# Kernel tuning notes

Measured on AMD Instinct MI355X. Metric: run time of the kernel, lower is better.

The kernel has to match this reference:

```python
"""One inference step of a 4-layer hybrid decoder trunk (RWKV-7 time mixing || chunked causal gMLP spatial gating).

Each layer: h -> RMSNorm -> ONE combined input projection whose columns are partitioned into
  RWKV-7 branch : r, k, v (D_R each), decay low-rank down (R_W), in-context-rate low-rank down (R_A)
                  [these columns pass through a learned width-2 token shift], SiLU gate (D_R)
  SGU branch    : u, v (D_G each), SiLU gate (D_G)
  merge gates   : gate_a, gate_b (D_MODEL each)
RWKV-7 branch: wkv7 per-token recurrence S_t = S_{t-1}(diag(w_t) - kk_t (kk_t*a_t)^T) + v_t k_t^T, y_t = S_t r_t,
  per-head group norm + bonus term, times SiLU gate, projected to D_MODEL.
SGU branch: u * (W_s LN(v) + b) with W_s a lower-triangular 128x128 position-mixing matrix per channel group
  applied inside 128-aligned chunks, times SiLU gate, projected to D_MODEL.
Merge: sigmoid(gate_a)*A + sigmoid(gate_b)*B, then one output projection, residual add. Final RMSNorm.

Inputs:
  x_prompt    (BATCH, SEQ, D_MODEL)      new sequences, positions 0..SEQ-1
  x_sample    (DEC_BATCH, DEC_SEQ, D_MODEL) new tokens at positions PAST_LEN..PAST_LEN+DEC_SEQ-1
  state_wkv   (DEPTH, DEC_BATCH, H_R, HEAD, HEAD)  RWKV-7 matrix state (value x key) per layer
  state_shift (DEPTH, DEC_BATCH, 1, D_SHIFT)       last pre-shift row of the token-shifted projection columns
  + weights (stacked over DEPTH).
Output tuple:
  y_prompt          (BATCH, SEQ, D_MODEL)
  y_sample          (DEC_BATCH, DEC_SEQ, D_MODEL)
  new_wkv_prompt    (DEPTH, BATCH, H_R, HEAD, HEAD)
  new_shift_prompt  (DEPTH, BATCH, 1, D_SHIFT)
  new_wkv_sample    (DEPTH, DEC_BATCH, H_R, HEAD, HEAD)
  new_shift_sample  (DEPTH, DEC_BATCH, 1, D_SHIFT)
  new_chunk_v_sample(DEPTH, DEC_BATCH, DEC_SEQ, D_G)  normalised SGU v rows of the new chunk
"""
import jax, jax.numpy as jnp
from jax import lax

D_MODEL = 2048
BATCH = 4
SEQ = 2048
DEPTH = 4
DEC_BATCH = 128
DEC_SEQ = 8

HEAD = 64
D_R = D_MODEL // 2
H_R = D_R // HEAD
R_W = 64
R_A = 64
D_SHIFT = 3 * D_R + R_W + R_A
CHUNK = 128
D_G = D_MODEL // 2
N_GROUPS = 8
GW = D_G // N_GROUPS
N_IN = D_SHIFT + D_R + 3 * D_G + 2 * D_MODEL
RMS_EPS = 1e-6
LN_EPS = 1e-5
GN_EPS = 64e-5


def rms_norm(x, g):
    xf = x.astype(jnp.float32)
    y = xf * lax.rsqrt(jnp.mean(xf * xf, axis=-1, keepdims=True) + RMS_EPS)
    return (y * g).astype(x.dtype)


def layer_norm(x, g, b):
    xf = x.astype(jnp.float32)
    mu = jnp.mean(xf, axis=-1, keepdims=True)
    var = jnp.mean(jnp.square(xf - mu), axis=-1, keepdims=True)
    return ((xf - mu) * lax.rsqrt(var + LN_EPS) * g + b).astype(x.dtype)


def wkv7_scan(S0, r, w, k, v, a, b):
    """Per-token RWKV-7 recurrence. r,w,k,v,a,b: (B,T,H,HEAD) f32; S0: (B,H,HEAD_v,HEAD_k)."""
    def step(S, inp):
        r_t, w_t, k_t, v_t, a_t, b_t = inp
        Sa = jnp.einsum('bhvk,bhk->bhv', S, a_t)
        S = S * w_t[:, :, None, :] + Sa[..., None] * b_t[:, :, None, :] + v_t[..., None] * k_t[:, :, None, :]
        y = jnp.einsum('bhvk,bhk->bhv', S, r_t)
        return S, y
    xs = tuple(jnp.swapaxes(t, 0, 1) for t in (r, w, k, v, a, b))
    S, ys = lax.scan(step, S0, xs)
    return S, jnp.swapaxes(ys, 0, 1)


def chunk_spatial_mix(vn, sgu_w, sgu_b):
    """Causal chunked position mixing. vn: (B,T,D_G); chunks of CHUNK start at multiples of CHUNK.
    T is either a multiple of CHUNK (prompt) or < CHUNK (first rows of a new chunk, sample)."""
    Bn, T, _ = vn.shape
    L = CHUNK if T % CHUNK == 0 else T
    C = T // L
    vr = vn.reshape(Bn, C, L, N_GROUPS, GW)
    mask = jnp.tril(jnp.ones((L, L), vn.dtype))
    Wm = sgu_w[:, :L, :L] * mask
    s = jnp.einsum('gts,bcsgd->bctgd', Wm, vr) + jnp.transpose(sgu_b[:, :L])[None, None, :, :, None]
    return s.reshape(Bn, T, D_G)


def mixer_layer(h, shift_prev, S0, norm_g, w_in, shift_mu, w0, w2, a0, a2, k_k, k_a, r_k,
                lnx_g, lnx_b, sgu_ln_g, sgu_ln_b, sgu_w, sgu_b, w_proj_a, w_proj_b, w_out):
    Bn, T, _ = h.shape
    xn = rms_norm(h, norm_g)
    z = xn @ w_in
    zs = z[..., :D_SHIFT]
    zs_prev = jnp.concatenate([shift_prev.astype(z.dtype), zs[:, :-1]], axis=1)
    zs_mix = zs + (zs_prev - zs) * shift_mu
    new_shift = zs[:, -1:]
    r, k, v, wd, ad = jnp.split(zs_mix, [D_R, 2 * D_R, 3 * D_R, 3 * D_R + R_W], axis=-1)
    g_r, u, vg, g_g, gate_a, gate_b = jnp.split(
        z[..., D_SHIFT:], [D_R, D_R + D_G, D_R + 2 * D_G, D_R + 3 * D_G, D_R + 3 * D_G + D_MODEL], axis=-1)

    f32 = jnp.float32
    r, k, v, wd, ad = (t.astype(f32) for t in (r, k, v, wd, ad))
    w_log = -jax.nn.softplus(-(w0 + jnp.tanh(wd) @ w2)) - 0.5
    decay = jnp.exp(-jnp.exp(w_log))
    a_gate = jax.nn.sigmoid(a0 + ad @ a2)
    kk = (k * k_k).reshape(Bn, T, H_R, HEAD)
    kk = kk / jnp.maximum(jnp.linalg.norm(kk, axis=-1, keepdims=True), 1e-12)
    k = k * (1.0 + (a_gate - 1.0) * k_a)
    hs = lambda t: t.reshape(Bn, T, H_R, HEAD)
    rh, kh, vh, ah = hs(r), hs(k), hs(v), hs(a_gate)
    S, y = wkv7_scan(S0.astype(f32), rh, hs(decay), kh, vh, -kk, kk * ah)
    mu = jnp.mean(y, axis=-1, keepdims=True)
    var = jnp.mean(jnp.square(y - mu), axis=-1, keepdims=True)
    y = (y - mu) * lax.rsqrt(var + GN_EPS) * lnx_g.reshape(H_R, HEAD) + lnx_b.reshape(H_R, HEAD)
    y = y + jnp.sum(rh * kh * r_k, axis=-1, keepdims=True) * vh
    y = y.reshape(Bn, T, D_R).astype(h.dtype)
    ya = (y * jax.nn.silu(g_r)) @ w_proj_a

    vn = layer_norm(vg, sgu_ln_g, sgu_ln_b)
    s = chunk_spatial_mix(vn, sgu_w, sgu_b)
    yb = (u * s * jax.nn.silu(g_g)) @ w_proj_b

    m = jax.nn.sigmoid(gate_a) * ya + jax.nn.sigmoid(gate_b) * yb
    return h + m @ w_out, new_shift, S, vn


def setup_inputs(seed: int = 0) -> dict:
    key = jax.random.key(seed)
    ks = jax.random.split(key, 32)
    nrm = lambda k, shape, s: jax.random.normal(k, shape, jnp.float32) * s
    return {
        "x_prompt": nrm(ks[0], (BATCH, SEQ, D_MODEL), 1.0),
        "x_sample": nrm(ks[1], (DEC_BATCH, DEC_SEQ, D_MODEL), 1.0),
        "state_wkv": nrm(ks[2], (DEPTH, DEC_BATCH, H_R, HEAD, HEAD), 0.3),
        "state_shift": nrm(ks[3], (DEPTH, DEC_BATCH, 1, D_SHIFT), 1.0),
        "norm_g": 1.0 + nrm(ks[4], (DEPTH, D_MODEL), 0.05),
        "w_in": nrm(ks[5], (DEPTH, D_MODEL, N_IN), D_MODEL ** -0.5),
        "shift_mu": jax.random.uniform(ks[6], (DEPTH, D_SHIFT), jnp.float32, 0.1, 0.9),
        "w0": nrm(ks[7], (DEPTH, D_R), 0.5),
        "w2": nrm(ks[8], (DEPTH, R_W, D_R), 0.5 * R_W ** -0.5),
        "a0": nrm(ks[9], (DEPTH, D_R), 0.1),
        "a2": nrm(ks[10], (DEPTH, R_A, D_R), R_A ** -0.5),
        "k_k": 0.85 + nrm(ks[11], (DEPTH, D_R), 0.05),
        "k_a": 1.0 + nrm(ks[12], (DEPTH, D_R), 0.05),
        "r_k": nrm(ks[13], (DEPTH, H_R, HEAD), 0.1),
        "lnx_g": 1.0 + nrm(ks[14], (DEPTH, D_R), 0.05),
        "lnx_b": nrm(ks[15], (DEPTH, D_R), 0.02),
        "sgu_ln_g": 1.0 + nrm(ks[16], (DEPTH, D_G), 0.05),
        "sgu_ln_b": nrm(ks[17], (DEPTH, D_G), 0.02),
        "sgu_w": nrm(ks[18], (DEPTH, N_GROUPS, CHUNK, CHUNK), CHUNK ** -0.5),
        "sgu_b": 1.0 + nrm(ks[19], (DEPTH, N_GROUPS, CHUNK), 0.1),
        "w_proj_a": nrm(ks[20], (DEPTH, D_R, D_MODEL), D_R ** -0.5),
        "w_proj_b": nrm(ks[21], (DEPTH, D_G, D_MODEL), D_G ** -0.5),
        "w_out": nrm(ks[22], (DEPTH, D_MODEL, D_MODEL), D_MODEL ** -0.5),
        "final_norm_g": 1.0 + nrm(ks[23], (D_MODEL,), 0.05),
    }


def reference(x_prompt, x_sample, state_wkv, state_shift, norm_g, w_in, shift_mu, w0, w2, a0, a2,
              k_k, k_a, r_k, lnx_g, lnx_b, sgu_ln_g, sgu_ln_b, sgu_w, sgu_b, w_proj_a, w_proj_b,
              w_out, final_norm_g):
    hp, hs = x_prompt, x_sample
    wkv_p, shift_p, wkv_s, shift_s, chunk_v_s = [], [], [], [], []
    shift0 = jnp.zeros((BATCH, 1, D_SHIFT), x_prompt.dtype)
    S0 = jnp.zeros((BATCH, H_R, HEAD, HEAD), jnp.float32)
    for l in range(DEPTH):
        lp = (norm_g[l], w_in[l], shift_mu[l], w0[l], w2[l], a0[l], a2[l], k_k[l], k_a[l], r_k[l],
              lnx_g[l], lnx_b[l], sgu_ln_g[l], sgu_ln_b[l], sgu_w[l], sgu_b[l],
              w_proj_a[l], w_proj_b[l], w_out[l])
        hp, sh_p, S_p, _ = mixer_layer(hp, shift0, S0, *lp)
        hs, sh_s, S_s, vn_s = mixer_layer(hs, state_shift[l], state_wkv[l], *lp)
        wkv_p.append(S_p)
        shift_p.append(sh_p)
        wkv_s.append(S_s.astype(state_wkv.dtype))
        shift_s.append(sh_s.astype(state_shift.dtype))
        chunk_v_s.append(vn_s)
    y_prompt = rms_norm(hp, final_norm_g)
    y_sample = rms_norm(hs, final_norm_g)
    return (y_prompt, y_sample, jnp.stack(wkv_p), jnp.stack(shift_p), jnp.stack(wkv_s),
            jnp.stack(shift_s), jnp.stack(chunk_v_s))
```

## Files before the change

kernel.hip:

```cpp
#include <hip/hip_runtime.h>
#include <hip/hip_cooperative_groups.h>
#include <cstdio>
namespace cg = cooperative_groups;

#ifndef MK_SINGLE
#define MK_SINGLE 1
#endif

#define LAS __attribute__((address_space(3)))
typedef unsigned short bf16_t;
typedef short bf16x8 __attribute__((ext_vector_type(8)));
typedef float f32x4 __attribute__((ext_vector_type(4)));
typedef float f32x2 __attribute__((ext_vector_type(2)));
typedef unsigned u32x4 __attribute__((ext_vector_type(4)));
typedef unsigned u32x2 __attribute__((ext_vector_type(2)));

constexpr int DM = 2048, DEPTH = 4;
constexpr int MP = 8192, MS = 1024, MT = 9216;
constexpr int DSH = 3200;
constexpr int NP = 11520;
constexpr int NIN = 11392;
constexpr int C_R = 0, C_K = 1024, C_V = 2048, C_WD = 3072, C_AD = 3136, C_GR = 3200, C_U = 4224, C_VG = 5248, C_GG = 6272, C_GA = 7296, C_GB = 9344;
constexpr size_t O_YP = 0, O_WKVP = 18874368, O_SHP = 19922944, O_WKVS = 19974144, O_SHS = 53528576, O_CV = 55166976;
constexpr int NPHASE = 1 + 7 * DEPTH;
constexpr int OT_PM0 = 28, OT_ROW0 = OT_PM0 * 256, OT_ROWS = MT - OT_ROW0;

constexpr int RDY_W0 = 3456 + 256;
constexpr int XCD_BAR_WORDS_C = RDY_W0 + 36 * 64;
struct Params { const float* in[24]; float* out; char* ws; };
constexpr size_t al256(size_t x) { return (x + 255) & ~(size_t)255; }
constexpr size_t WS_WINT = 0;
constexpr size_t WS_PABT = WS_WINT + al256((size_t)DEPTH * NP * DM * 2);
constexpr size_t WS_WOT = WS_PABT + al256((size_t)DEPTH * DM * DM * 2);
constexpr size_t WS_XN = WS_WOT + al256((size_t)DEPTH * DM * DM * 2);
constexpr size_t WS_Z = WS_XN + al256((size_t)MT * DM * 2);
constexpr size_t WS_VNT = WS_Z + al256((size_t)MT * NP * 2);
constexpr size_t WS_VNTS = WS_VNT + al256((size_t)64 * 1024 * 128 * 2);
constexpr size_t WS_YAB = WS_VNTS + al256((size_t)128 * 1024 * 8 * 2);
constexpr size_t WS_M = WS_YAB + al256((size_t)MT * DM * 2);
constexpr size_t WS_H = WS_M + al256((size_t)MT * DM * 2);
constexpr size_t WS_REC = WS_H + al256((size_t)MT * DM * 4);
constexpr int RECF = 256;
constexpr size_t WS_YBUF = WS_REC + al256((size_t)MT * 16 * RECF * 4);
constexpr size_t WS_PART = WS_YBUF + al256((size_t)MT * 1024 * 4);
constexpr size_t WS_W2T = WS_PART + al256((size_t)2 * OT_ROWS * DM * 4);
constexpr size_t WS_A2T = WS_W2T + al256((size_t)DEPTH * 1024 * 64 * 2);
constexpr size_t WS_BAR = WS_A2T + al256((size_t)DEPTH * 1024 * 64 * 2);
constexpr size_t WS_END = WS_BAR + al256((size_t)XCD_BAR_WORDS_C * 4);
#define P_X_PROMPT (p.in[0])
#define P_X_SAMPLE (p.in[1])
#define P_STATE_WKV (p.in[2])
#define P_STATE_SHIFT (p.in[3])
#define P_NORM_G (p.in[4])
#define P_W_IN (p.in[5])
#define P_SHIFT_MU (p.in[6])
#define P_W0 (p.in[7])
#define P_W2 (p.in[8])
#define P_A0 (p.in[9])
#define P_A2 (p.in[10])
#define P_K_K (p.in[11])
#define P_K_A (p.in[12])
#define P_R_K (p.in[13])
#define P_LNX_G (p.in[14])
#define P_LNX_B (p.in[15])
#define P_SGU_LN_G (p.in[16])
#define P_SGU_LN_B (p.in[17])
#define P_SGU_W (p.in[18])
#define P_SGU_B (p.in[19])
#define P_W_PROJ_A (p.in[20])
#define P_W_PROJ_B (p.in[21])
#define P_W_OUT (p.in[22])
#define P_FINAL_G (p.in[23])
#define P_WINT ((bf16_t*)(p.ws + WS_WINT))
#define P_PABT ((bf16_t*)(p.ws + WS_PABT))
#define P_WOT ((bf16_t*)(p.ws + WS_WOT))
#define P_XN ((bf16_t*)(p.ws + WS_XN))
#define P_Z ((bf16_t*)(p.ws + WS_Z))
#define P_VNT ((bf16_t*)(p.ws + WS_VNT))
#define P_VNTS ((bf16_t*)(p.ws + WS_VNTS))
#define P_YAB ((bf16_t*)(p.ws + WS_YAB))
#define P_M ((bf16_t*)(p.ws + WS_M))
#define P_H ((float*)(p.ws + WS_H))
#define P_REC ((float*)(p.ws + WS_REC))
#define P_YBUF ((float*)(p.ws + WS_YBUF))
#define P_PART ((float*)(p.ws + WS_PART))
#define P_W2T ((bf16_t*)(p.ws + WS_W2T))
#define P_A2T ((bf16_t*)(p.ws + WS_A2T))

extern __shared__ __attribute__((aligned(16))) unsigned char smem_raw[];

__device__ __forceinline__ int otid() { int t = threadIdx.x; asm volatile("" : "+v"(t)); return t; }
__device__ __forceinline__ float bf2f(bf16_t v) { return __uint_as_float(((unsigned)v) << 16); }
__device__ __forceinline__ float bflo(unsigned v) { return __uint_as_float(v << 16); }
__device__ __forceinline__ float bfhi(unsigned v) { return __uint_as_float(v & 0xffff0000u); }
__device__ __forceinline__ unsigned pk_bf16(float lo, float hi) { unsigned r; asm("v_cvt_pk_bf16_f32 %0, %1, %2" : "=v"(r) : "v"(lo), "v"(hi)); return r; }
template <int CTRL> __device__ __forceinline__ float dppf(float x) { return __int_as_float(__builtin_amdgcn_update_dpp(0, __float_as_int(x), CTRL, 0xF, 0xF, true)); }
__device__ __forceinline__ float red16(float x) { x += dppf<0xB1>(x); x += dppf<0x4E>(x); x += dppf<0x141>(x); x += dppf<0x140>(x); return x; }
__device__ __forceinline__ void red16x2(float& x, float& y) { x += dppf<0xB1>(x); y += dppf<0xB1>(y); x += dppf<0x4E>(x); y += dppf<0x4E>(y); x += dppf<0x141>(x); y += dppf<0x141>(y); x += dppf<0x140>(x); y += dppf<0x140>(y); }
__device__ __forceinline__ float red32(float x) { x = red16(x); x += __shfl_xor(x, 16); return x; }
__device__ __forceinline__ float red64(float x) { x = red16(x); x += __shfl_xor(x, 16); x += __shfl_xor(x, 32); return x; }
__device__ __forceinline__ float sigmoidf_(float x) { return __builtin_amdgcn_rcpf(1.f + __expf(-x)); }
__device__ __forceinline__ float tanhf_(float x) { const float e = __expf(2.f * fminf(fmaxf(x, -15.f), 15.f)); return 1.f - 2.f * __builtin_amdgcn_rcpf(1.f + e); }
__device__ __forceinline__ float siluf_(float x) { return x * __builtin_amdgcn_rcpf(1.f + __expf(-x)); }

namespace pg8 {
constexpr int TAILK = 2;
constexpr int BM = 256, BK = 64, HALF = 128, HTB = HALF * BK * 2, STAGE_BYTES = 8 * HTB, NXCD = 8, WGM = 8;
__device__ __forceinline__ int lds_byte(int r, int c) { const int st = (r >> 4) * 2 + (c >> 5), rr = r & 15, cc = c & 31, ob = rr * 64 + cc * 2; return st * 1024 + (ob ^ (((ob >> 9) & 1) << 5)); }
__device__ __forceinline__ void stage_rc(int b, int& R, int& C) { const int st = b / 1024, sb = b % 1024, swz = sb ^ (((sb >> 9) & 1) << 5); R = (st >> 1) * 16 + swz / 64; C = (st & 1) * 32 + (swz % 64) / 2; }
__device__ __forceinline__ int perm32(int rho) { const int n = rho >> 4, i = rho & 15; return 8 * (i >> 2) + 4 * n + (i & 3); }
struct Unit { int pm, pn, seg, nt, kofs; };
struct Gemm { const bf16_t* A; const bf16_t* Bt; int M, N, K; };
struct StaticOrder {
    int nM, nN, nwg, G, c;
    __device__ void init(int M, int N, int K, int G_, int c_, int split_ = 0, int tail_pm0_ = 0) { nM = M / BM; nN = N / BM; nwg = nM * nN; G = G_; c = c_; split = split_; ntk = K / BK; tail_pm0 = tail_pm0_;
        tail_full = 0; tail_shift = 0; rot = 0; tail_base = -1; ready = nullptr; need = 0u; }
    int split, ntk;
    int tail_pm0, tail_full, tail_shift, rot, tail_base;
    unsigned* ready; unsigned need;
    __device__ static void map(int wgid, int nM_, int nN_, int& pm, int& pn) {
        const int nw_ = nM_ * nN_; { const int q = nw_ / NXCD, r = nw_ % NXCD, xcd = wgid % NXCD, off = wgid / NXCD; wgid = (xcd < r ? xcd * (q + 1) : r * (q + 1) + (xcd - r) * q) + off; }
        const int nig = WGM * nN_, gid = wgid / nig, fm = gid * WGM, gsz = (nM_ - fm) < WGM ? (nM_ - fm) : WGM;
        pm = fm + ((wgid % nig) % gsz); pn = (wgid % nig) / gsz;
    }
    __device__ bool next(int i, Unit& u) const {
        const int sg = split ? (i & 1) : 0; if (split) i >>= 1;
        const long L = (long)i * G + (rot ? (c + G - rot) % G : c);
        if (tail_pm0 > 0) {
            const int nmain = tail_pm0 * nN, tb = tail_base >= 0 ? tail_base : nmain;
            if (L < nmain && (tail_base < 0 || L < tail_base)) { map((int)L, tail_pm0, nN, u.pm, u.pn); u.seg = sg; u.nt = split ? ntk / 2 : ntk; u.kofs = sg * u.nt; return true; }
            const long sidx = L - tb - tail_shift; if (sidx < 0) return false;
            if (tail_full) { if (sidx >= (long)(nM - tail_pm0) * nN) return false;
                u.pm = tail_pm0 + (int)sidx / nN; u.pn = (int)sidx % nN; u.seg = sg; u.nt = split ? ntk / 2 : ntk; u.kofs = sg * u.nt; return true; }
            if (sidx >= (long)(nM - tail_pm0) * nN * TAILK) return false;
            const int tt = (int)(sidx / TAILK), sl = (int)(sidx % TAILK); u.pm = tail_pm0 + tt / nN; u.pn = tt % nN; u.seg = 1 + sl; u.nt = ntk / TAILK; u.kofs = sl * (ntk / TAILK); return true;
        }
        if (L >= nwg) return false;
        map((int)L, nM, nN, u.pm, u.pn); u.seg = sg; u.nt = split ? ntk / 2 : ntk; u.kofs = sg * u.nt; return true;
    }
    __device__ __forceinline__ void a_ready(const Unit& u) const {
        if (ready == nullptr) return;
        if (threadIdx.x < 64) {
            unsigned polls = 0;
            while ((unsigned)__builtin_amdgcn_readfirstlane(__hip_atomic_load(ready + 64 * u.pm, __ATOMIC_RELAXED, __HIP_MEMORY_SCOPE_AGENT)) < need) { if (++polls > (1u << 22)) break; __builtin_amdgcn_s_sleep(2); }
            __builtin_amdgcn_fence(__ATOMIC_ACQUIRE, "agent");
            asm volatile("s_waitcnt vmcnt(0)" ::: "memory");
        }
        asm volatile("" ::: "memory"); __builtin_amdgcn_s_barrier(); asm volatile("" ::: "memory");
    }
};

template <class Epi, class Sched>
__device__ __forceinline__ void gemm_phase(LAS unsigned char* lds, const Gemm g, const Sched& S, const Epi& E) {
    const int tid = otid(), wid = __builtin_amdgcn_readfirstlane(tid >> 6), lane = tid & 63, wr = wid >> 2, wc = wid & 3, fr = lane & 15, fq = lane >> 4;
    const int ld = g.K;
    unsigned voffA[2], voffB[2];
#pragma unroll
    for (int i = 0; i < 2; ++i) { int R, C; stage_rc(tid * 16 + i * 8192, R, C); const int Rb = Epi::PERM ? ((R & ~31) + perm32(R & 31)) : R;
        voffA[i] = (unsigned)(R * ld + C) * 2u; voffB[i] = (unsigned)(Rb * ld + C) * 2u; }
    const size_t kstep = (size_t)(BK * 2);
    const size_t hstep = (size_t)HALF * ld * 2;
    const size_t tstep = 2 * hstep;
    const unsigned ldsw = (unsigned)wid * 1024u;
    const int aoff = lds_byte(wr * 64 + fr, fq * 8), boff = lds_byte(wc * 32 + fr, fq * 8);
#define PG8_SA(b, h) (((b) * 2 + (h)) * HTB)
#define PG8_SB(b, h) ((4 + (b) * 2 + (h)) * HTB)
#define PG8_STAGE(bufoff, gbase, voff) do { _Pragma("unroll") for (int _i = 0; _i < 2; ++_i) \
        __builtin_amdgcn_global_load_lds((const unsigned*)((const char*)(gbase) + (voff)[_i]), (LAS unsigned*)(lds + (bufoff) + ldsw + _i * 8192), 16, 0, 0); } while (0)
#define PG8_LDA(dst, b, h) do { _Pragma("unroll") for (int m = 0; m < 4; ++m) _Pragma("unroll") for (int k = 0; k < 2; ++k) dst[m][k] = *(const LAS bf16x8*)(lds + PG8_SA(b, h) + aoff + m * 2048 + k * 1024); } while (0)
#define PG8_LDB(dst, b, h) do { _Pragma("unroll") for (int n = 0; n < 2; ++n) _Pragma("unroll") for (int k = 0; k < 2; ++k) dst[n][k] = *(const LAS bf16x8*)(lds + PG8_SB(b, h) + boff + n * 2048 + k * 1024); } while (0)
#define PG8_MMA(ai, bj, At, Bt) do { __builtin_amdgcn_s_setprio(1); _Pragma("unroll") for (int m = 0; m < 4; ++m) _Pragma("unroll") for (int n = 0; n < 2; ++n) _Pragma("unroll") for (int k = 0; k < 2; ++k) \
        acc[ai][bj][m][n] = __builtin_amdgcn_mfma_f32_16x16x32_bf16(Bt[n][k], At[m][k], acc[ai][bj][m][n], 0, 0, 0); __builtin_amdgcn_s_setprio(0); } while (0)
#define PG8_WAIT_V(n) asm volatile("s_waitcnt vmcnt(" #n ")" ::: "memory")
#define PG8_WAIT_L(n) asm volatile("s_waitcnt lgkmcnt(" #n ")" ::: "memory")
#define PG8_BAR __builtin_amdgcn_s_barrier()
#define PG8_SCHED __builtin_amdgcn_sched_barrier(0)
    Unit cur, nxt; int ui = 0;
    if (!S.next(0, cur)) return;
    S.a_ready(cur);
    f32x4 acc[2][2][4][2];
#pragma unroll
    for (int a = 0; a < 2; ++a)
#pragma unroll
        for (int b = 0; b < 2; ++b)
#pragma unroll
            for (int m = 0; m < 4; ++m)
#pragma unroll
                for (int n = 0; n < 2; ++n) acc[a][b][m][n] = (f32x4){0.f, 0.f, 0.f, 0.f};
    bf16x8 At[4][2], B0[2][2], B1[2][2];
    const char* cA = (const char*)g.A + (size_t)cur.pm * tstep + (size_t)cur.kofs * kstep; const char* cB = (const char*)g.Bt + (size_t)cur.pn * tstep + (size_t)cur.kofs * kstep;
    PG8_STAGE(PG8_SB(0, 0), cB, voffB); PG8_STAGE(PG8_SA(0, 0), cA, voffA); PG8_STAGE(PG8_SB(0, 1), cB + hstep, voffB); PG8_STAGE(PG8_SA(0, 1), cA + hstep, voffA);
    if (wr == 1) PG8_BAR;
    PG8_WAIT_V(4); PG8_BAR;
    PG8_STAGE(PG8_SB(1, 0), cB + kstep, voffB); PG8_STAGE(PG8_SA(1, 0), cA + kstep, voffA); PG8_STAGE(PG8_SB(1, 1), cB + hstep + kstep, voffB);
    PG8_WAIT_V(6); PG8_BAR;
    for (;;) {
        const bool has_next = S.next(ui + 1, nxt);
        const char* nA = has_next ? (const char*)g.A + (size_t)nxt.pm * tstep + (size_t)nxt.kofs * kstep : cA; const char* nB = has_next ? (const char*)g.Bt + (size_t)nxt.pn * tstep + (size_t)nxt.kofs * kstep : cB;
        const int nt = cur.nt;
        for (int t = 0; t < nt; t += 2) {
            const bool last = (t == nt - 2);
            if (last && has_next) S.a_ready(nxt);
            const char* a1 = cA + (size_t)(t + 1) * kstep;
            const char* a2 = last ? nA : cA + (size_t)(t + 2) * kstep; const char* b2 = last ? nB : cB + (size_t)(t + 2) * kstep;
            const char* a3 = a2 + kstep; const char* b3 = b2 + kstep;
            PG8_LDB(B0, 0, 0); PG8_SCHED; PG8_LDA(At, 0, 0); PG8_STAGE(PG8_SA(1, 1), a1 + hstep, voffA);
            PG8_WAIT_L(8); PG8_BAR; PG8_WAIT_L(0); PG8_MMA(0, 0, At, B0); PG8_BAR; PG8_SCHED;
            PG8_LDB(B1, 0, 1); PG8_STAGE(PG8_SB(0, 0), b2, voffB);
            PG8_BAR; PG8_WAIT_L(0); PG8_MMA(0, 1, At, B1); PG8_BAR;
            PG8_LDA(At, 0, 1); PG8_STAGE(PG8_SA(0, 0), a2, voffA);
            PG8_BAR; PG8_WAIT_L(0); PG8_MMA(1, 0, At, B0); PG8_BAR; PG8_SCHED;
            PG8_STAGE(PG8_SB(0, 1), b2 + hstep, voffB);
            PG8_WAIT_V(6); PG8_BAR; PG8_MMA(1, 1, At, B1); PG8_BAR;
            PG8_LDB(B0, 1, 0); PG8_SCHED; PG8_LDA(At, 1, 0); PG8_STAGE(PG8_SA(0, 1), a2 + hstep, voffA);
            PG8_WAIT_L(8); PG8_BAR; PG8_WAIT_L(0); PG8_MMA(0, 0, At, B0); PG8_BAR; PG8_SCHED;
            PG8_LDB(B1, 1, 1); PG8_STAGE(PG8_SB(1, 0), b3, voffB);
            PG8_BAR; PG8_WAIT_L(0); PG8_MMA(0, 1, At, B1); PG8_BAR;
            PG8_LDA(At, 1, 1); PG8_STAGE(PG8_SA(1, 0), a3, voffA);
            PG8_BAR; PG8_WAIT_L(0); PG8_MMA(1, 0, At, B0); PG8_BAR; PG8_SCHED;
            PG8_STAGE(PG8_SB(1, 1), b3 + hstep, voffB);
            PG8_WAIT_V(6); PG8_BAR; PG8_MMA(1, 1, At, B1); PG8_BAR;
        }
        E(acc, cur, wr, wc, fr, fq);
        if (!has_next) break;
        if (!(Epi::SPLIT2 && cur.seg == 0))
#pragma unroll
        for (int a = 0; a < 2; ++a)
#pragma unroll
            for (int b = 0; b < 2; ++b)
#pragma unroll
                for (int m = 0; m < 4; ++m)
#pragma unroll
                    for (int n = 0; n < 2; ++n) acc[a][b][m][n] = (f32x4){0.f, 0.f, 0.f, 0.f};
        cur = nxt; cA = nA; cB = nB; ++ui;
    }
    PG8_WAIT_V(0);
    if (wr == 0) PG8_BAR;
    PG8_BAR;
#undef PG8_SA
#undef PG8_SB
#undef PG8_STAGE
#undef PG8_LDA
#undef PG8_LDB
#undef PG8_MMA
#undef PG8_WAIT_V
#undef PG8_WAIT_L
#undef PG8_BAR
#undef PG8_SCHED
}
}

struct EpiZ {
    static constexpr bool PERM = true, SPLIT2 = false;
    bf16_t* Z;
    __device__ __forceinline__ void operator()(f32x4 (&acc)[2][2][4][2], const pg8::Unit& u, int wr, int wc, int fr, int fq) const {
        const int row0 = u.pm * 256 + wr * 64 + fr, col0 = u.pn * 256 + wc * 32 + 8 * fq;
#pragma unroll
        for (int ai = 0; ai < 2; ++ai)
#pragma unroll
            for (int m = 0; m < 4; ++m) { bf16_t* rowp = Z + (size_t)(row0 + ai * 128 + m * 16) * NP + col0;
#pragma unroll
                for (int bj = 0; bj < 2; ++bj) { const f32x4 v0 = acc[ai][bj][m][0], v1 = acc[ai][bj][m][1];
                    u32x4 o; o[0] = pk_bf16(v0[0], v0[1]); o[1] = pk_bf16(v0[2], v0[3]); o[2] = pk_bf16(v1[0], v1[1]); o[3] = pk_bf16(v1[2], v1[3]);
                    *(u32x4*)(rowp + bj * 128) = o; } }
    }
};
struct EpiMerge {
    static constexpr bool PERM = true, SPLIT2 = true;
    const bf16_t* Z; bf16_t* Mo; unsigned* ready;
    __device__ __forceinline__ void mid(f32x4 (&acc)[2][2][4][2], const pg8::Unit& u, int wr, int wc, int fr, int fq) const {
        const int row0 = u.pm * 256 + wr * 64 + fr, col0 = u.pn * 256 + wc * 32 + 8 * fq;
#pragma unroll
        for (int ai = 0; ai < 2; ++ai)
#pragma unroll
            for (int m = 0; m < 4; ++m) { const bf16_t* zr = Z + (size_t)(row0 + ai * 128 + m * 16) * NP + col0;
#pragma unroll
                for (int bj = 0; bj < 2; ++bj) { const u32x4 ga = *(const u32x4*)(zr + C_GA + bj * 128), gb = *(const u32x4*)(zr + C_GB + bj * 128);
#pragma unroll
                    for (int q = 0; q < 4; ++q) { const float a0 = bflo(ga[q]), a1 = bfhi(ga[q]), b0 = bflo(gb[q]), b1 = bfhi(gb[q]);
                        const float r0 = (1.f + __expf(-b0)) * __builtin_amdgcn_rcpf(1.f + __expf(-a0)), r1 = (1.f + __expf(-b1)) * __builtin_amdgcn_rcpf(1.f + __expf(-a1));
                        acc[ai][bj][m][q >> 1][(q & 1) * 2] *= r0; acc[ai][bj][m][q >> 1][(q & 1) * 2 + 1] *= r1; } } }
    }
    __device__ __forceinline__ void fin(f32x4 (&acc)[2][2][4][2], const pg8::Unit& u, int wr, int wc, int fr, int fq) const {
        const int row0 = u.pm * 256 + wr * 64 + fr, col0 = u.pn * 256 + wc * 32 + 8 * fq;
        const __amdgpu_buffer_rsrc_t rs = __builtin_amdgcn_make_buffer_rsrc((void*)Mo, 0, MT * DM * 2, 0x00020000);
#pragma unroll
        for (int ai = 0; ai < 2; ++ai)
#pragma unroll
            for (int m = 0; m < 4; ++m) { const size_t r = (size_t)(row0 + ai * 128 + m * 16); const bf16_t* zr = Z + r * NP + col0; const unsigned mo = (unsigned)((r * DM + col0) * 2);
#pragma unroll
                for (int bj = 0; bj < 2; ++bj) { const u32x4 gb = *(const u32x4*)(zr + C_GB + bj * 128); u32x4 o;
#pragma unroll
                    for (int q = 0; q < 4; ++q) { const float s0 = sigmoidf_(bflo(gb[q])), s1 = sigmoidf_(bfhi(gb[q]));
                        o[q] = pk_bf16(acc[ai][bj][m][q >> 1][(q & 1) * 2] * s0, acc[ai][bj][m][q >> 1][(q & 1) * 2 + 1] * s1); }
                    __builtin_amdgcn_raw_buffer_store_b128(o, rs, mo + bj * 256, 0, 16); } }
        asm volatile("s_waitcnt vmcnt(0)" ::: "memory");
        if (fr == 0 && fq == 0) (void)__hip_atomic_fetch_add(ready + 64 * u.pm, 1u, __ATOMIC_RELAXED, __HIP_MEMORY_SCOPE_AGENT);
    }
    __device__ __forceinline__ void operator()(f32x4 (&acc)[2][2][4][2], const pg8::Unit& u, int wr, int wc, int fr, int fq) const {
        if (u.seg == 0) mid(acc, u, wr, wc, fr, fq); else fin(acc, u, wr, wc, fr, fq);
    }
};
struct EpiOut {
    static constexpr bool PERM = false, SPLIT2 = false;
    const float* hp; const float* hs; float* Ho; float* Part;
    __device__ __forceinline__ void operator()(f32x4 (&acc)[2][2][4][2], const pg8::Unit& u, int wr, int wc, int fr, int fq) const {
        const int row0 = u.pm * 256 + wr * 64 + fr, col0 = u.pn * 256 + wc * 32 + 4 * fq;
        if (u.seg) {
            float* pb = Part + ((size_t)(u.seg - 1) * OT_ROWS + (row0 - OT_ROW0)) * DM + col0;
#pragma unroll
            for (int ai = 0; ai < 2; ++ai)
#pragma unroll
                for (int m = 0; m < 4; ++m)
#pragma unroll
                    for (int bj = 0; bj < 2; ++bj)
#pragma unroll
                        for (int n = 0; n < 2; ++n) *(f32x4*)(pb + (size_t)(ai * 128 + m * 16) * DM + bj * 128 + n * 16) = acc[ai][bj][m][n];
            return;
        }
        const float* src = (u.pm < 32) ? hp + (size_t)row0 * DM : hs + (size_t)(row0 - MP) * DM;
#pragma unroll
        for (int ai = 0; ai < 2; ++ai)
#pragma unroll
            for (int m = 0; m < 4; ++m) { const size_t ro = (size_t)(ai * 128 + m * 16) * DM + col0; float* dst = Ho + (size_t)row0 * DM + ro;
#pragma unroll
                for (int bj = 0; bj < 2; ++bj)
#pragma unroll
                    for (int n = 0; n < 2; ++n) { const f32x4 o = *(const f32x4*)(src + ro + bj * 128 + n * 16) + acc[ai][bj][m][n]; *(f32x4*)(dst + bj * 128 + n * 16) = o; } }
    }
};

__device__ __forceinline__ void conv_unit(const float* __restrict__ W, int K, int N, int Npad, bf16_t* __restrict__ Wt, int ldt, int unit, int lane) {
    const int nnb = Npad >> 6; const int kb = unit / nnb, nb = unit - kb * nnb;
    const int n = nb * 64 + lane, k0 = kb * 64;
    bf16_t* dst = Wt + (size_t)n * ldt + k0;
    if (n < N) {
        const float* src = W + (size_t)k0 * N + n;
        float v[64];
#pragma unroll
        for (int j = 0; j < 64; ++j) v[j] = src[(size_t)j * N];
#pragma unroll
        for (int kk = 0; kk < 64; kk += 8) { u32x4 o; o[0] = pk_bf16(v[kk], v[kk + 1]); o[1] = pk_bf16(v[kk + 2], v[kk + 3]); o[2] = pk_bf16(v[kk + 4], v[kk + 5]); o[3] = pk_bf16(v[kk + 6], v[kk + 7]);
            *(u32x4*)(dst + kk) = o; }
    } else {
#pragma unroll
        for (int kk = 0; kk < 64; kk += 8) *(u32x4*)(dst + kk) = (u32x4){0u, 0u, 0u, 0u};
    }
}
__device__ void phase_convert(const Params& p, int l, int gw, int nw) {
    const int lane = otid() & 63;
    constexpr int U_IN = (NP / 64) * 32, U_P = 32 * 16, U_O = 32 * 32, U_L = U_IN + 2 * U_P + U_O;
    for (int u = gw; u < U_L; u += nw) {
        int r = u;
        if (r < U_IN) conv_unit(P_W_IN + (size_t)l * DM * NIN, DM, NIN, NP, P_WINT + (size_t)l * NP * DM, DM, r, lane);
        else if ((r -= U_IN) < U_P) conv_unit(P_W_PROJ_A + (size_t)l * 1024 * DM, 1024, DM, DM, P_PABT + (size_t)l * DM * DM, DM, r, lane);
        else if ((r -= U_P) < U_P) conv_unit(P_W_PROJ_B + (size_t)l * 1024 * DM, 1024, DM, DM, P_PABT + (size_t)l * DM * DM + 1024, DM, r, lane);
        else { r -= U_P; conv_unit(P_W_OUT + (size_t)l * DM * DM, DM, DM, DM, P_WOT + (size_t)l * DM * DM, DM, r, lane); }
    }
}

__device__ void phase_rmsnorm(const float* hp, const float* hs, const float* g, bf16_t* obf, float* of32, const float* part, float* hs_w) {
    const int lane = otid() & 63, gw = blockIdx.x * 8 + (otid() >> 6), nw = gridDim.x * 8;
    for (int row = gw; row < MT; row += nw) {
        const f32x4* x = (const f32x4*)(row < MP ? hp + (size_t)row * DM : hs + (size_t)(row - MP) * DM);
        f32x4 v[8]; float ss = 0.f;
#pragma unroll
        for (int i = 0; i < 8; ++i) v[i] = x[lane + 64 * i];
        if (part && row >= OT_ROW0) {
#pragma unroll
            for (int sl = 0; sl < pg8::TAILK; ++sl) { const f32x4* pp = (const f32x4*)(part + ((size_t)sl * OT_ROWS + (row - OT_ROW0)) * DM);
#pragma unroll
                for (int i = 0; i < 8; ++i) v[i] += pp[lane + 64 * i]; }
#pragma unroll
            for (int i = 0; i < 8; ++i) ((f32x4*)(hs_w + (size_t)row * DM))[lane + 64 * i] = v[i];
        }
#pragma unroll
        for (int i = 0; i < 8; ++i) ss += v[i][0] * v[i][0] + v[i][1] * v[i][1] + v[i][2] * v[i][2] + v[i][3] * v[i][3];
        ss = red64(ss);
        const float rstd = rsqrtf(ss * (1.f / DM) + 1e-6f);
#pragma unroll
        for (int i = 0; i < 8; ++i) { const f32x4 gg = ((const f32x4*)g)[lane + 64 * i]; const f32x4 o = v[i] * rstd * gg;
            if (obf) { u32x2 w; w[0] = pk_bf16(o[0], o[1]); w[1] = pk_bf16(o[2], o[3]); *(u32x2*)(obf + (size_t)row * DM + (lane + 64 * i) * 4) = w; }
            else *(f32x4*)(of32 + (size_t)row * DM + (lane + 64 * i) * 4) = o; }
    }
}

__device__ void phase_prep(const Params& p, int l) {
    LAS float* sm = (LAS float*)smem_raw;
    LAS bf16_t* twb = (LAS bf16_t*)sm;
    LAS bf16_t* adb = twb + 16 * 72;
    LAS float* red = sm + 1152;
    LAS float* lwla = sm + 2048;
    const int tid = otid(), lane = tid & 63, wv = tid >> 6;
    const int c = tid * 2;
    const float* mu = P_SHIFT_MU + l * DSH;
    for (int i = tid; i < 2 * 8 * 72 / 2; i += 512) { const int m_ = i / 288, r_ = i % 288; ((LAS unsigned*)(twb + m_ * 16 * 72 + 8 * 72))[r_] = 0u; }
    unsigned* qhead = (unsigned*)(p.ws + WS_BAR) + 3456 + 64 * l;
    LAS int* qslot = (LAS int*)(sm + 1300);
    for (;;) {
        if (tid == 0) *qslot = (int)__hip_atomic_fetch_add(qhead, 1u, __ATOMIC_RELAXED, __HIP_MEMORY_SCOPE_AGENT);
        __syncthreads();
        const int qi = *qslot;
        if (qi >= MT / 8) break;
        const int item = qi < MS / 8 ? MP / 8 + qi : qi - MS / 8;
        const int row0 = item * 8;
        const bool samp = row0 >= MP;
        const int sb = (row0 - MP) >> 3, pb = row0 >> 11, t0 = row0 & 2047;
        const bf16_t* zr = P_Z + (size_t)row0 * NP;
        const float* sprev = P_STATE_SHIFT + (size_t)(l * 128 + (samp ? sb : 0)) * DSH;
        const bool zprev = (!samp) && (t0 == 0);
        {
            const int j = tid & 127, col = C_WD + j, tp = tid >> 7;
            const float m_ = mu[col];
#pragma unroll
            for (int tt = 0; tt < 2; ++tt) { const int t = tp * 2 + tt;
                const float cur = bf2f(zr[(size_t)t * NP + col]);
                float prv;
                if (t == 0) prv = samp ? sprev[col] : (zprev ? 0.f : bf2f(*(zr + col - NP))); else prv = bf2f(zr[(size_t)(t - 1) * NP + col]);
                const float mix = cur + (prv - cur) * m_;
                if (j < 64) twb[t * 72 + j] = (bf16_t)(pk_bf16(tanhf_(mix), 0.f) & 0xffffu); else adb[t * 72 + j - 64] = (bf16_t)(pk_bf16(mix, 0.f) & 0xffffu); }
        }
        unsigned vgw[8];
#pragma unroll
        for (int t = 0; t < 8; ++t) vgw[t] = *(const unsigned*)(zr + (size_t)t * NP + C_VG + c);
        float rm[8][2], km[8][2], vm[8][2];
#pragma unroll
        for (int sec = 0; sec < 3; ++sec) { const int col = sec * 1024 + c;
            float p0, p1;
            if (samp) { const f32x2 s2 = *(const f32x2*)(sprev + col); p0 = s2[0]; p1 = s2[1]; }
            else if (zprev) { p0 = 0.f; p1 = 0.f; }
            else { const unsigned w = *(const unsigned*)(zr + col - NP); p0 = bflo(w); p1 = bfhi(w); }
            const f32x2 m2 = *(const f32x2*)(mu + col);
#pragma unroll
            for (int t = 0; t < 8; ++t) { const unsigned w = *(const unsigned*)(zr + (size_t)t * NP + col); const float c0 = bflo(w), c1 = bfhi(w);
                const float x0 = c0 + (p0 - c0) * m2[0], x1 = c1 + (p1 - c1) * m2[1];
                if (sec == 0) { rm[t][0] = x0; rm[t][1] = x1; } else if (sec == 1) { km[t][0] = x0; km[t][1] = x1; } else { vm[t][0] = x0; vm[t][1] = x1; }
                p0 = c0; p1 = c1; } }
        __syncthreads();
        {
            const int fr = lane & 15, fq = lane >> 4;
            bf16x8 aw[2], aa[2];
#pragma unroll
            for (int ks = 0; ks < 2; ++ks) { aw[ks] = *(const LAS bf16x8*)(twb + fr * 72 + ks * 32 + fq * 8); aa[ks] = *(const LAS bf16x8*)(adb + fr * 72 + ks * 32 + fq * 8); }
            const bf16_t* w2t = P_W2T + ((size_t)l * 1024 + wv * 128 + fr) * 64 + fq * 8;
            const bf16_t* a2t = P_A2T + ((size_t)l * 1024 + wv * 128 + fr) * 64 + fq * 8;
#pragma unroll
            for (int nt = 0; nt < 8; ++nt) {
                f32x4 dw = (f32x4){0.f, 0.f, 0.f, 0.f}, da = (f32x4){0.f, 0.f, 0.f, 0.f};
#pragma unroll
                for (int ks = 0; ks < 2; ++ks) { const bf16x8 bw = *(const bf16x8*)(w2t + nt * 16 * 64 + ks * 32), ba = *(const bf16x8*)(a2t + nt * 16 * 64 + ks * 32);
                    dw = __builtin_amdgcn_mfma_f32_16x16x32_bf16(aw[ks], bw, dw, 0, 0, 0); da = __builtin_amdgcn_mfma_f32_16x16x32_bf16(aa[ks], ba, da, 0, 0, 0); }
                if (fq < 2) { const int ch = wv * 128 + nt * 16 + fr;
#pragma unroll
                    for (int r = 0; r < 4; ++r) *(LAS f32x2*)(lwla + ((fq * 4 + r) * 1024 + ch) * 2) = (f32x2){dw[r], da[r]}; }
            }
        }
        __syncthreads();
        float lw[8][2], la[8][2];
        { const f32x2 w0v = *(const f32x2*)(P_W0 + l * 1024 + c), a0v = *(const f32x2*)(P_A0 + l * 1024 + c);
#pragma unroll
          for (int t = 0; t < 8; ++t) { const f32x4 v = *(const LAS f32x4*)(lwla + (t * 1024 + c) * 2);
              lw[t][0] = w0v[0] + v[0]; la[t][0] = a0v[0] + v[1]; lw[t][1] = w0v[1] + v[2]; la[t][1] = a0v[1] + v[3]; } }
        {
            const f32x2 kkv = *(const f32x2*)(P_K_K + l * 1024 + c), kav = *(const f32x2*)(P_K_A + l * 1024 + c);
            const int hh = c >> 6, cc = c & 63;
#pragma unroll
            for (int t = 0; t < 8; ++t) {
                float dec[2], ag[2], kk[2], kp[2];
#pragma unroll
                for (int e = 0; e < 2; ++e) { const float y = -lw[t][e]; const float sp = fmaxf(y, 0.f) + __logf(1.f + __expf(-fabsf(y)));
                    const float wl = -sp - 0.5f; dec[e] = __expf(-__expf(wl)); ag[e] = sigmoidf_(la[t][e]); kk[e] = km[t][e] * kkv[e]; kp[e] = km[t][e] * (1.f + (ag[e] - 1.f) * kav[e]); }
                const float ss = red32(kk[0] * kk[0] + kk[1] * kk[1]);
                const float inv = __builtin_amdgcn_rsqf(fmaxf(ss, 1e-24f));
                float* rc = P_REC + ((size_t)(row0 + t) * 16 + hh) * RECF;
                u32x4 pkd; pkd[0] = pk_bf16(rm[t][0], rm[t][1]); pkd[1] = pk_bf16(kp[0], kp[1]); pkd[2] = pk_bf16(-kk[0] * inv, -kk[1] * inv); pkd[3] = pk_bf16(kk[0] * inv * ag[0], kk[1] * inv * ag[1]);
                *(u32x4*)(rc + (cc >> 1) * 4) = pkd;
                *(f32x4*)(rc + 128 + (cc >> 1) * 4) = (f32x4){dec[0], dec[1], vm[t][0], vm[t][1]};
            }
        }
// ... 216 lines not shown
        const float rs = rsqrtf(var + 64e-5f);
        const float srk = red16(r4[0] * k4[0] * rk[0] + r4[1] * k4[1] * rk[1] + r4[2] * k4[2] * rk[2] + r4[3] * k4[3] * rk[3]);
        const f32x4 lg = *(const f32x4*)(P_LNX_G + (size_t)l * 1024 + ch), lb = *(const f32x4*)(P_LNX_B + (size_t)l * 1024 + ch);
        const u32x2 gr = *(const u32x2*)(P_Z + (size_t)row * NP + C_GR + ch);
        const f32x4 yo = d * rs * lg + lb + srk * v4;
        u32x2 o; o[0] = pk_bf16(yo[0] * siluf_(bflo(gr[0])), yo[1] * siluf_(bfhi(gr[0]))); o[1] = pk_bf16(yo[2] * siluf_(bflo(gr[1])), yo[3] * siluf_(bfhi(gr[1])));
        *(u32x2*)(P_YAB + (size_t)row * DM + ch) = o;
    }
}


#define XB_TMO      128
#define XB_XCNT(j)  (256  + 64 * (j))
#define XB_XSUB(j)  (1280 + 64 * (j))
#define XB_XGEN(j)  (2304 + 64 * (j))
#define XB_TOP      3328
#define XB_TOPGEN   3392
#define XCD_BAR_WORDS 3456
#define XB_SPIN_CAP (1u << 20)
__device__ __forceinline__ unsigned xb_ld(unsigned* p)              { return __hip_atomic_load(p, __ATOMIC_RELAXED, __HIP_MEMORY_SCOPE_AGENT); }
__device__ __forceinline__ unsigned xb_add(unsigned* p, unsigned v) { return __hip_atomic_fetch_add(p, v, __ATOMIC_RELAXED, __HIP_MEMORY_SCOPE_AGENT); }
__device__ __forceinline__ unsigned xb_xcc_id() { return (unsigned)__builtin_amdgcn_s_getreg((3 << 11) | 20) & 0xFu; }
#define XB_SPIN(cond, bar) do { unsigned _sp = 0; while (cond) { __builtin_amdgcn_s_sleep(1); \
    if ((++_sp & 255u) == 0u) { if (xb_ld(&(bar)[XB_TMO])) break; if (_sp > XB_SPIN_CAP) { atomicAdd(&(bar)[XB_TMO], 1u); break; } } } } while (0)
struct XcdBarrier { unsigned* bar; unsigned x; volatile LAS unsigned* st; };
__device__ __forceinline__ XcdBarrier xcd_barrier_post(unsigned* bar, volatile LAS unsigned* st) {
    XcdBarrier b; b.bar = bar; b.x = xb_xcc_id(); b.st = st;
    if (threadIdx.x == 0) (void)xb_add(&bar[XB_XCNT(b.x)], 1u);
    return b;
}
__device__ __forceinline__ void xcd_barrier_complete(unsigned* bar, unsigned x, unsigned& nloc, unsigned& nx) {
    const unsigned G = gridDim.x * gridDim.y * gridDim.z;
    unsigned sum, cnt, mine, sp = 0u;
    for (;;) {
        sum = 0u; cnt = 0u; mine = 0u;
#pragma unroll
        for (unsigned j = 0; j < 16; ++j) { const unsigned c = xb_ld(&bar[XB_XCNT(j)]); sum += c; cnt += (c > 0u) ? 1u : 0u; mine = (j == x) ? c : mine; }
        if (sum == G) break;
        __builtin_amdgcn_s_sleep(1);
        if ((++sp & 255u) == 0u) { if (xb_ld(&bar[XB_TMO])) break; if (sp > XB_SPIN_CAP) { atomicAdd(&bar[XB_TMO], 1u); break; } }
    }
    nloc = mine > 0u ? mine : 1u; nx = cnt > 0u ? cnt : 1u;
}
__device__ __forceinline__ void xcd_barrier(const XcdBarrier& b) {
    asm volatile("s_waitcnt vmcnt(0)" ::: "memory");
    __syncthreads();
    if (threadIdx.x == 0) {
        unsigned* bar = b.bar;
        __builtin_amdgcn_s_waitcnt(0);
        unsigned nloc = b.st[0], nx = b.st[1];
        if (nloc == 0u) { xcd_barrier_complete(bar, b.x, nloc, nx); b.st[0] = nloc; b.st[1] = nx; }
        const unsigned old = xb_add(&bar[XB_XSUB(b.x)], 1u);
        const unsigned gen = old / nloc;
        if (old + 1u == (gen + 1u) * nloc) {
            __builtin_amdgcn_fence(__ATOMIC_RELEASE, "agent");
            asm volatile("s_waitcnt vmcnt(0)" ::: "memory");
            const unsigned og = xb_add(&bar[XB_TOP], 1u);
            const unsigned tg = og / nx;
            if (og + 1u == (tg + 1u) * nx) xb_add(&bar[XB_TOPGEN], 1u);
            else XB_SPIN(xb_ld(&bar[XB_TOPGEN]) == tg, bar);
            __builtin_amdgcn_fence(__ATOMIC_ACQUIRE, "agent");
            xb_add(&bar[XB_XGEN(b.x)], 1u);
            asm volatile("s_waitcnt vmcnt(0)" ::: "memory");
        } else {
            XB_SPIN(xb_ld(&bar[XB_XGEN(b.x)]) == gen, bar);
            __builtin_amdgcn_fence(__ATOMIC_ACQUIRE, "agent");
            asm volatile("s_waitcnt vmcnt(0)" ::: "memory");
        }
    }
    __syncthreads();
}

template <int ST> __device__ __forceinline__ void run_stage(const Params& p, int l) {
    LAS unsigned char* lds = (LAS unsigned char*)smem_raw;
    pg8::StaticOrder S;
    if (ST == 7) { { const int gw = blockIdx.x * 8 + (otid() >> 6), lane = otid() & 63;
                     if (gw < 128) { const int l2 = gw >> 5, m2 = (gw >> 4) & 1, u2 = gw & 15;
                         conv_unit((m2 ? P_A2 : P_W2) + (size_t)l2 * 64 * 1024, 64, 1024, 1024, (m2 ? P_A2T : P_W2T) + (size_t)l2 * 1024 * 64, 64, u2, lane); } }
                   { const f32x4* xs = (const f32x4*)P_X_SAMPLE; f32x4* hd = (f32x4*)(P_H + (size_t)MP * DM);
                     for (int i = blockIdx.x * 512 + otid(); i < MS * DM / 4; i += gridDim.x * 512) hd[i] = xs[i];
                     const f32x4* xp = (const f32x4*)(P_X_PROMPT + (size_t)OT_ROW0 * DM); f32x4* hq = (f32x4*)(P_H + (size_t)OT_ROW0 * DM);
                     for (int i = blockIdx.x * 512 + otid(); i < (MP - OT_ROW0) * DM / 4; i += gridDim.x * 512) hq[i] = xp[i]; }
                   phase_convert(p, 0, blockIdx.x * 8 + (otid() >> 6), gridDim.x * 8); phase_rmsnorm(P_X_PROMPT, P_X_SAMPLE, P_NORM_G, P_XN, nullptr, nullptr, nullptr); }
    if (ST == 0) { pg8::Gemm g{P_XN, P_WINT + (size_t)l * NP * DM, MT, NP, DM}; S.init(MT, NP, DM, gridDim.x, blockIdx.x); EpiZ e{P_Z}; pg8::gemm_phase(lds, g, S, e); }
    if (ST == 1) phase_prep(p, l);
    if (ST == 2) phase_scan(p, l);
    if (ST == 3) phase_post(p, l);
    if (ST == 4) { pg8::Gemm g{P_YAB, P_PABT + (size_t)l * DM * DM, MT, DM, DM}; S.init(MT, DM, DM, gridDim.x, blockIdx.x, 1, MP / 256); S.tail_full = 1; EpiMerge e{P_Z, P_M, (unsigned*)(p.ws + WS_BAR) + RDY_W0}; pg8::gemm_phase(lds, g, S, e); }
    if (ST == 5) { pg8::Gemm g{P_M, P_WOT + (size_t)l * DM * DM, MT, DM, DM}; S.init(MT, DM, DM, gridDim.x, blockIdx.x, 0, OT_PM0);
                   S.rot = 32; S.tail_base = gridDim.x;
                   S.ready = (unsigned*)(p.ws + WS_BAR) + RDY_W0; S.need = 64u * (unsigned)(l + 1);
                   EpiOut e{l == 0 ? P_X_PROMPT : P_H, P_H + (size_t)MP * DM, P_H, P_PART}; pg8::gemm_phase(lds, g, S, e); }
    if (ST == 6) { if (l < DEPTH - 1) phase_rmsnorm(P_H, P_H + (size_t)MP * DM, P_NORM_G + (size_t)(l + 1) * DM, P_XN, nullptr, P_PART, P_H);
                   else phase_rmsnorm(P_H, P_H + (size_t)MP * DM, P_FINAL_G, nullptr, p.out + O_YP, P_PART, P_H); }
}

#if MK_SINGLE
#ifndef REP0
#define REP0 1
#endif
#ifndef REP1
#define REP1 1
#endif
#ifndef REP2
#define REP2 1
#endif
#ifndef REP3
#define REP3 1
#endif
#ifndef REP4
#define REP4 1
#endif
#ifndef REP6
#define REP6 1
#endif
#ifndef REP7
#define REP7 1
#endif
__global__ void __launch_bounds__(512, 2) mega(Params p) {
    cg::grid_group grid = cg::this_grid();
    __shared__ uint4 xb_words;
    if (threadIdx.x == 0) xb_words = make_uint4(0u, 0u, 0u, 0u);
    __syncthreads();
    const XcdBarrier xb = xcd_barrier_post((unsigned*)(p.ws + WS_BAR), (volatile LAS unsigned*)&xb_words);
#define GSYNC() xcd_barrier(xb)
    for (int r = 0; r < REP7; ++r) { run_stage<7>(p, 0); grid.sync(); }
    for (int l = 0; l < DEPTH; ++l) {
        for (int r = 0; r < REP0; ++r) { run_stage<0>(p, l); GSYNC(); }
        for (int r = 0; r < REP1; ++r) { run_stage<1>(p, l); GSYNC(); }
        for (int r = 0; r < REP2; ++r) { run_stage<2>(p, l); GSYNC(); }
        for (int r = 0; r < REP3; ++r) { run_stage<3>(p, l); GSYNC(); }
        for (int r = 0; r < REP4; ++r) { run_stage<4>(p, l); }
        run_stage<5>(p, l); GSYNC();
        for (int r = 0; r < REP6; ++r) { run_stage<6>(p, l); if (l + 1 < DEPTH || r + 1 < REP6) GSYNC(); }
    }
}
#else
template <int ST> __global__ void __launch_bounds__(512, 2) stage_k(Params p, int l) { run_stage<ST>(p, l); }
#endif

template <class K> static void set_lds(K k, size_t bytes) { (void)hipFuncSetAttribute((const void*)k, hipFuncAttributeMaxDynamicSharedMemorySize, (int)bytes); }

extern "C" void kernel_launch(void* const* d_in, const int* in_sizes, int n_in, void* d_out, int out_size, void* d_ws, size_t ws_size, hipStream_t stream) {
    constexpr size_t kDynLds = 131072;
    static int grid_blocks = 0;
    if (!grid_blocks) {
        int dev = 0, cus = 0;
        (void)hipGetDevice(&dev);
        (void)hipDeviceGetAttribute(&cus, hipDeviceAttributeMultiprocessorCount, dev);
#if MK_SINGLE
        int per_cu = 0;
        set_lds(mega, kDynLds);
        (void)hipOccupancyMaxActiveBlocksPerMultiprocessor(&per_cu, mega, 512, kDynLds);
        if (per_cu < 1) fprintf(stderr, "occupancy query returned %d\n", per_cu);
#else
        set_lds(stage_k<0>, kDynLds); set_lds(stage_k<1>, kDynLds); set_lds(stage_k<2>, kDynLds); set_lds(stage_k<3>, kDynLds);
        set_lds(stage_k<4>, kDynLds); set_lds(stage_k<5>, kDynLds); set_lds(stage_k<6>, kDynLds); set_lds(stage_k<7>, kDynLds);
#endif
        grid_blocks = cus > 0 ? cus : 256;
    }
    Params p{};
    for (int i = 0; i < 24; ++i) p.in[i] = (const float*)d_in[i];
    p.out = (float*)d_out; p.ws = (char*)d_ws;
    if (ws_size < WS_END) fprintf(stderr, "workspace too small: %zu < %zu\n", ws_size, (size_t)WS_END);
#if MK_SINGLE
    (void)hipMemsetAsync(p.ws + WS_BAR, 0, (size_t)XCD_BAR_WORDS_C * 4, stream);
    void* args[] = {&p};
    hipError_t e = hipLaunchCooperativeKernel((void*)mega, dim3(grid_blocks), dim3(512), args, kDynLds, stream);
    if (e != hipSuccess) fprintf(stderr, "cooperative launch failed: %s (grid %d)\n", hipGetErrorString(e), grid_blocks);
#else
    const dim3 G(grid_blocks), B(512);
    hipLaunchKernelGGL(stage_k<7>, G, B, kDynLds, stream, p, 0);
    for (int l = 0; l < DEPTH; ++l) {
        hipLaunchKernelGGL(stage_k<0>, G, B, kDynLds, stream, p, l);
        hipLaunchKernelGGL(stage_k<1>, G, B, kDynLds, stream, p, l);
        hipLaunchKernelGGL(stage_k<2>, G, B, kDynLds, stream, p, l);
        hipLaunchKernelGGL(stage_k<3>, G, B, kDynLds, stream, p, l);
        hipLaunchKernelGGL(stage_k<4>, G, B, kDynLds, stream, p, l);
        hipLaunchKernelGGL(stage_k<5>, G, B, kDynLds, stream, p, l);
        hipLaunchKernelGGL(stage_k<6>, G, B, kDynLds, stream, p, l);
    }
#endif
}
```

Baseline: 4.752 ms.

## Replace post-input-GEMM grid barrier with per-tile completion counter for prep

Removes the grid barrier between the input projection GEMM and the prep phase. The GEMM now runs in a fixed order that computes the first 25 column tiles (the token-shifted RWKV columns prep needs) for all row blocks before the rest. Those tiles are written with buffer stores and bump an atomic counter. Prep polls that counter before starting, so it can overlap with the remaining GEMM tiles. The risk is correctness: later stages that read other Z columns (gates, SGU) are now ordered only by the later barriers, and prep blocks spin while GEMM work is still pending.

```diff
diff --git a/kernel.hip b/kernel.hip
--- a/kernel.hip
+++ b/kernel.hip
@@ -26,7 +26,9 @@
 constexpr int OT_PM0 = 28, OT_ROW0 = OT_PM0 * 256, OT_ROWS = MT - OT_ROW0;
 
 constexpr int RDY_W0 = 3456 + 256;
-constexpr int XCD_BAR_WORDS_C = RDY_W0 + 36 * 64;
+constexpr int ZD_W = RDY_W0 + 36 * 64;
+constexpr int ZP_PN = 25;
+constexpr int XCD_BAR_WORDS_C = ZD_W + 64;
 struct Params { const float* in[24]; float* out; char* ws; };
 constexpr size_t al256(size_t x) { return (x + 255) & ~(size_t)255; }
 constexpr size_t WS_WINT = 0;
@@ -150,6 +152,18 @@
     }
 };
 
+struct ZOrder {
+    int G, c, ntk;
+    __device__ void init(int K, int G_, int c_) { G = G_; c = c_; ntk = K / BK; }
+    __device__ bool next(int i, Unit& u) const {
+        constexpr int nA = (MT / 256) * ZP_PN, nB = (MT / 256) * (NP / 256 - ZP_PN);
+        const long L = (long)i * G + c; if (L >= nA + nB) return false;
+        if (L < nA) StaticOrder::map((int)L, MT / 256, ZP_PN, u.pm, u.pn); else { StaticOrder::map((int)(L - nA), MT / 256, NP / 256 - ZP_PN, u.pm, u.pn); u.pn += ZP_PN; }
+        u.seg = 0; u.nt = ntk; u.kofs = 0; return true;
+    }
+    __device__ __forceinline__ void a_ready(const Unit&) const {}
+};
+
 template <class Epi, class Sched>
 __device__ __forceinline__ void gemm_phase(LAS unsigned char* lds, const Gemm g, const Sched& S, const Epi& E) {
     const int tid = otid(), wid = __builtin_amdgcn_readfirstlane(tid >> 6), lane = tid & 63, wr = wid >> 2, wc = wid & 3, fr = lane & 15, fq = lane >> 4;
@@ -252,9 +266,23 @@
 
 struct EpiZ {
     static constexpr bool PERM = true, SPLIT2 = false;
-    bf16_t* Z;
+    bf16_t* Z; unsigned* zdone;
     __device__ __forceinline__ void operator()(f32x4 (&acc)[2][2][4][2], const pg8::Unit& u, int wr, int wc, int fr, int fq) const {
         const int row0 = u.pm * 256 + wr * 64 + fr, col0 = u.pn * 256 + wc * 32 + 8 * fq;
+        if (u.pn < ZP_PN) {
+            const __amdgpu_buffer_rsrc_t zrs = __builtin_amdgcn_make_buffer_rsrc((void*)Z, 0, MT * NP * 2, 0x00020000);
+#pragma unroll
+            for (int ai = 0; ai < 2; ++ai)
+#pragma unroll
+                for (int m = 0; m < 4; ++m) { const unsigned zo = (unsigned)(((size_t)(row0 + ai * 128 + m * 16) * NP + col0) * 2);
+#pragma unroll
+                    for (int bj = 0; bj < 2; ++bj) { const f32x4 v0 = acc[ai][bj][m][0], v1 = acc[ai][bj][m][1];
+                        u32x4 o; o[0] = pk_bf16(v0[0], v0[1]); o[1] = pk_bf16(v0[2], v0[3]); o[2] = pk_bf16(v1[0], v1[1]); o[3] = pk_bf16(v1[2], v1[3]);
+                        __builtin_amdgcn_raw_buffer_store_b128(o, zrs, zo + bj * 256, 0, 16); } }
+            asm volatile("s_waitcnt vmcnt(0)" ::: "memory");
+            if (fr == 0 && fq == 0) (void)__hip_atomic_fetch_add(zdone, 1u, __ATOMIC_RELAXED, __HIP_MEMORY_SCOPE_AGENT);
+            return;
+        }
 #pragma unroll
         for (int ai = 0; ai < 2; ++ai)
 #pragma unroll
@@ -395,6 +423,12 @@
     const int c = tid * 2;
     const float* mu = P_SHIFT_MU + l * DSH;
     for (int i = tid; i < 2 * 8 * 72 / 2; i += 512) { const int m_ = i / 288, r_ = i % 288; ((LAS unsigned*)(twb + m_ * 16 * 72 + 8 * 72))[r_] = 0u; }
+    {
+        if (tid == 0) { const unsigned need = (unsigned)((MT / 256) * ZP_PN * 8) * (unsigned)(l + 1); unsigned* zd = (unsigned*)(p.ws + WS_BAR) + ZD_W; unsigned polls = 0;
+            while (__hip_atomic_load(zd, __ATOMIC_RELAXED, __HIP_MEMORY_SCOPE_AGENT) < need) { if (++polls > (1u << 22)) break; __builtin_amdgcn_s_sleep(4); }
+            __builtin_amdgcn_fence(__ATOMIC_ACQUIRE, "agent"); asm volatile("s_waitcnt vmcnt(0)" ::: "memory"); }
+        __syncthreads();
+    }
     unsigned* qhead = (unsigned*)(p.ws + WS_BAR) + 3456 + 64 * l;
     LAS int* qslot = (LAS int*)(sm + 1300);
     for (;;) {
@@ -777,7 +811,7 @@
                      const f32x4* xp = (const f32x4*)(P_X_PROMPT + (size_t)OT_ROW0 * DM); f32x4* hq = (f32x4*)(P_H + (size_t)OT_ROW0 * DM);
                      for (int i = blockIdx.x * 512 + otid(); i < (MP - OT_ROW0) * DM / 4; i += gridDim.x * 512) hq[i] = xp[i]; }
                    phase_convert(p, 0, blockIdx.x * 8 + (otid() >> 6), gridDim.x * 8); phase_rmsnorm(P_X_PROMPT, P_X_SAMPLE, P_NORM_G, P_XN, nullptr, nullptr, nullptr); }
-    if (ST == 0) { pg8::Gemm g{P_XN, P_WINT + (size_t)l * NP * DM, MT, NP, DM}; S.init(MT, NP, DM, gridDim.x, blockIdx.x); EpiZ e{P_Z}; pg8::gemm_phase(lds, g, S, e); }
+    if (ST == 0) { pg8::Gemm g{P_XN, P_WINT + (size_t)l * NP * DM, MT, NP, DM}; pg8::ZOrder SZ; SZ.init(DM, gridDim.x, blockIdx.x); EpiZ e{P_Z, (unsigned*)(p.ws + WS_BAR) + ZD_W}; pg8::gemm_phase(lds, g, SZ, e); }
     if (ST == 1) phase_prep(p, l);
     if (ST == 2) phase_scan(p, l);
     if (ST == 3) phase_post(p, l);
@@ -821,7 +855,7 @@
 #define GSYNC() xcd_barrier(xb)
     for (int r = 0; r < REP7; ++r) { run_stage<7>(p, 0); grid.sync(); }
     for (int l = 0; l < DEPTH; ++l) {
-        for (int r = 0; r < REP0; ++r) { run_stage<0>(p, l); GSYNC(); }
+        for (int r = 0; r < REP0; ++r) { run_stage<0>(p, l); }
         for (int r = 0; r < REP1; ++r) { run_stage<1>(p, l); GSYNC(); }
         for (int r = 0; r < REP2; ++r) { run_stage<2>(p, l); GSYNC(); }
         for (int r = 0; r < REP3; ++r) { run_stage<3>(p, l); GSYNC(); }
```

New measurement: 4.662 ms. Within noise of the previous version (-1.9%).
